# Performance work log

Hardware: AMD Instinct MI355X
Metric: run time of the kernel (lower is better)

Reference implementation:

```python
import numpy as np
import jax
import jax.numpy as jnp
from jax import lax

D_MODEL = 1024
BATCH = 4
SEQ = 8192
DEPTH = 1

HEAD_DIM = 64
NSA_HEADS = 8
NSA_KV_HEADS = 2
NSA_GROUP = NSA_HEADS // NSA_KV_HEADS
MOBA_HEADS = 8
D_NSA = NSA_HEADS * HEAD_DIM
D_NSA_KV = NSA_KV_HEADS * HEAD_DIM
D_MOBA = MOBA_HEADS * HEAD_DIM
D_MIX = D_NSA + D_MOBA
N_NSA_BRANCHES = 3
ROPE_THETA = 500000.0
ROPE_DIM = HEAD_DIM // 4
CMP_BLOCK = 32
CMP_STRIDE = 16
CMP_HIDDEN = 4 * HEAD_DIM
SEL_BLOCK = 64
SEL_TOPK = 16
WINDOW = 512
NSA_Q_CHUNK = 64
MOBA_BLOCK = 256
MOBA_TOPK = 3
MOBA_Q_CHUNK = 32
LN_EPS = 1e-5
DEEPNORM_ALPHA = (2.0 * DEPTH) ** 0.25
DEEPNORM_BETA = (8.0 * DEPTH) ** -0.25
NEG_BIG = -1e30
POS_BIG = 1e30

PROJ_SIZES = (D_NSA, D_NSA_KV, D_NSA_KV, D_NSA_KV, D_NSA_KV, D_NSA_KV, D_NSA_KV,
              N_NSA_BRANCHES * NSA_HEADS, D_NSA, D_MOBA, D_MOBA, D_MOBA, D_MOBA)
VALUE_SLOTS = (2, 4, 6, 11)
D_PROJ = sum(PROJ_SIZES)
PROJ_OFFSETS = tuple(int(o) for o in np.cumsum(PROJ_SIZES)[:-1])


def rope_tables(T):
    inv_freq = ROPE_THETA ** (-jnp.arange(0, ROPE_DIM, 2, dtype=jnp.float32) / ROPE_DIM)
    ang = jnp.arange(T, dtype=jnp.float32)[:, None] * inv_freq[None, :]
    return jnp.cos(ang), jnp.sin(ang)


def partial_rope(x, cos, sin):
    half = ROPE_DIM // 2
    xr = x[..., :ROPE_DIM].astype(jnp.float32)
    x1, x2 = xr[..., :half], xr[..., half:]
    c = cos[None, :, None, :]
    s = sin[None, :, None, :]
    rot = jnp.concatenate([x1 * c - x2 * s, x2 * c + x1 * s], axis=-1).astype(x.dtype)
    return jnp.concatenate([rot, x[..., ROPE_DIM:]], axis=-1)


def masked_softmax(s, mask):
    s = jnp.where(mask, s.astype(jnp.float32), NEG_BIG)
    m = jnp.max(s, axis=-1, keepdims=True)
    e = jnp.where(mask, jnp.exp(s - m), 0.0)
    d = jnp.sum(e, axis=-1, keepdims=True)
    return e / jnp.where(d > 0, d, 1.0)


def layer_norm(h, gain, bias):
    hf = h.astype(jnp.float32)
    mu = jnp.mean(hf, axis=-1, keepdims=True)
    var = jnp.mean(jnp.square(hf - mu), axis=-1, keepdims=True)
    y = (hf - mu) * lax.rsqrt(var + LN_EPS) * gain.astype(jnp.float32) + bias.astype(jnp.float32)
    return y.astype(h.dtype)


def gather_blocks(blocks, idx):
    return jax.vmap(jax.vmap(lambda bl, ix: bl[ix]))(blocks, idx)


def compress(kv, pos, w1, b1, w2):
    B, T, G, d = kv.shape
    n_per = CMP_BLOCK // CMP_STRIDE
    nc0 = T // CMP_STRIDE
    nc = nc0 - n_per + 1
    ch = kv.reshape(B, nc0, CMP_STRIDE, G, d)
    blocks = jnp.concatenate([ch[:, i:i + nc] for i in range(n_per)], axis=2)
    blocks = blocks + pos[None, None, :, None, :]
    flat = blocks.transpose(0, 3, 1, 2, 4).reshape(B, G, nc, CMP_BLOCK * d)
    return jax.nn.silu(flat @ w1 + b1) @ w2


def nsa_attention(q, k_cmp, v_cmp, k_slc, v_slc, k_win, v_win, gate_logits,
                  cmp_pos_k, cmp_w1_k, cmp_b1_k, cmp_w2_k,
                  cmp_pos_v, cmp_w1_v, cmp_b1_v, cmp_w2_v, cos, sin):
    B, T = q.shape[0], q.shape[1]
    G, R, d = NSA_KV_HEADS, NSA_GROUP, HEAD_DIM
    scale = d ** -0.5

    def to_groups(a):
        return a.reshape(B, T, G, R, d).transpose(0, 2, 3, 1, 4)

    q_raw = to_groups(q)
    q_rot = to_groups(partial_rope(q, cos, sin))

    kc = compress(k_cmp, cmp_pos_k, cmp_w1_k, cmp_b1_k, cmp_w2_k)
    vc = compress(v_cmp, cmp_pos_v, cmp_w1_v, cmp_b1_v, cmp_w2_v)
    nc = kc.shape[2]
    ns = T // SEL_BLOCK
    ks = partial_rope(k_slc, cos, sin).transpose(0, 2, 1, 3).reshape(B, G, ns, SEL_BLOCK, d)
    vs = v_slc.transpose(0, 2, 1, 3).reshape(B, G, ns, SEL_BLOCK, d)
    pad = ((0, 0), (0, 0), (WINDOW, 0), (0, 0))
    kw = jnp.pad(partial_rope(k_win, cos, sin).transpose(0, 2, 1, 3), pad)
    vw = jnp.pad(v_win.transpose(0, 2, 1, 3), pad)
    gates = jax.nn.sigmoid(gate_logits.astype(jnp.float32)).reshape(B, T, G, R, N_NSA_BRANCHES)
    gates = gates.transpose(0, 2, 3, 1, 4)

    c_start = jnp.arange(nc)[:, None] * CMP_STRIDE
    s_start = jnp.arange(ns)[None, :] * SEL_BLOCK
    overlap = ((c_start < s_start + SEL_BLOCK) & (c_start + CMP_BLOCK > s_start)).astype(jnp.float32)
    cmp_end = jnp.arange(nc) * CMP_STRIDE + CMP_BLOCK - 1
    n_sel = min(SEL_TOPK, ns)
    Qc = NSA_Q_CHUNK
    blk_ids = jnp.arange(ns)

    def chunk(c):
        s0 = c * Qc
        t = s0 + jnp.arange(Qc)
        qr = lax.dynamic_slice_in_dim(q_rot, s0, Qc, axis=3)
        qn = lax.dynamic_slice_in_dim(q_raw, s0, Qc, axis=3)
        g = lax.dynamic_slice_in_dim(gates, s0, Qc, axis=3)

        sc = jnp.einsum('bghqd,bgcd->bghqc', qn, kc) * scale
        pc = masked_softmax(sc, cmp_end[None, :] <= t[:, None])
        o_cmp = jnp.einsum('bghqc,bgcd->bghqd', pc.astype(vc.dtype), vc)

        imp = jnp.einsum('bghqc,cs->bgqs', pc, overlap)
        qblk = (t // SEL_BLOCK)[:, None]
        forced = (blk_ids[None, :] == 0) | (blk_ids[None, :] == qblk) | (blk_ids[None, :] == qblk - 1)
        imp = jnp.where(forced, POS_BIG, jnp.where(blk_ids[None, :] > qblk, NEG_BIG, imp))
        _, idx = lax.top_k(imp, n_sel)
        gk = gather_blocks(ks, idx)
        gv = gather_blocks(vs, idx)
        kpos = idx[..., None] * SEL_BLOCK + jnp.arange(SEL_BLOCK)
        ms = (kpos <= t[None, None, :, None, None]).reshape(B, G, 1, Qc, n_sel * SEL_BLOCK)
        ss = jnp.einsum('bghqd,bgqnld->bghqnl', qr, gk) * scale
        ps = masked_softmax(ss.reshape(B, G, R, Qc, n_sel * SEL_BLOCK), ms)
        ps = ps.reshape(ss.shape).astype(gv.dtype)
        o_slc = jnp.einsum('bghqnl,bgqnld->bghqd', ps, gv)

        kwin = lax.dynamic_slice_in_dim(kw, s0, Qc + WINDOW, axis=2)
        vwin = lax.dynamic_slice_in_dim(vw, s0, Qc + WINDOW, axis=2)
        kpos_w = (s0 - WINDOW + jnp.arange(Qc + WINDOW))[None, :]
        mw = (kpos_w <= t[:, None]) & (kpos_w > t[:, None] - WINDOW) & (kpos_w >= 0)
        sw = jnp.einsum('bghqd,bgkd->bghqk', qr, kwin) * scale
        pw = masked_softmax(sw, mw).astype(vwin.dtype)
        o_win = jnp.einsum('bghqk,bgkd->bghqd', pw, vwin)

        o = g[..., 0:1] * o_cmp + g[..., 1:2] * o_slc + g[..., 2:3] * o_win
        return o.astype(q.dtype)

    out = lax.map(chunk, jnp.arange(T // Qc))
    return out.transpose(1, 0, 4, 2, 3, 5).reshape(B, T, D_NSA)


def moba_attention(q, k, v, cos, sin):
    B, T = q.shape[0], q.shape[1]
    H, d, MB = MOBA_HEADS, HEAD_DIM, MOBA_BLOCK
    scale = d ** -0.5
    nb = max(-(-T // MB), 2)
    Tp = nb * MB
    pad = ((0, 0), (0, Tp - T), (0, 0), (0, 0))
    qp = jnp.pad(partial_rope(q, cos, sin), pad).transpose(0, 2, 1, 3)
    kp = jnp.pad(partial_rope(k, cos, sin), pad).transpose(0, 2, 1, 3)
    vp = jnp.pad(v, pad).transpose(0, 2, 1, 3)
    kb = kp.reshape(B, H, nb, MB, d)
    vb = vp.reshape(B, H, nb, MB, d)
    kmean = jnp.mean(kb.astype(jnp.float32), axis=3)
    k_top = min(MOBA_TOPK, nb - 1)
    Qc = MOBA_Q_CHUNK
    blk_ids = jnp.arange(nb)

    def chunk(c):
        s0 = c * Qc
        own = s0 // MB
        t = s0 + jnp.arange(Qc)
        qc = lax.dynamic_slice_in_dim(qp, s0, Qc, axis=2)
        sg = jnp.einsum('bhqd,bhnd->bhqn', qc.astype(jnp.float32), kmean)
        sg = jnp.where(blk_ids < own, sg, NEG_BIG)
        _, idx = lax.top_k(sg, k_top)
        valid = idx < own
        gk = gather_blocks(kb, idx)
        gv = gather_blocks(vb, idx)
        sp = jnp.einsum('bhqd,bhqnld->bhqnl', qc, gk).reshape(B, H, Qc, k_top * MB)
        mp = jnp.broadcast_to(valid[..., None], (B, H, Qc, k_top, MB)).reshape(B, H, Qc, k_top * MB)
        ko = lax.dynamic_slice_in_dim(kp, own * MB, MB, axis=2)
        vo = lax.dynamic_slice_in_dim(vp, own * MB, MB, axis=2)
        so = jnp.einsum('bhqd,bhld->bhql', qc, ko)
        mo = jnp.broadcast_to((own * MB + jnp.arange(MB))[None, :] <= t[:, None], so.shape)
        s = jnp.concatenate([sp, so], axis=-1) * scale
        m = jnp.concatenate([mp, mo], axis=-1)
        p = masked_softmax(s, m).astype(v.dtype)
        pp = p[..., :k_top * MB].reshape(B, H, Qc, k_top, MB)
        o = jnp.einsum('bhqnl,bhqnld->bhqd', pp, gv) + jnp.einsum('bhql,bhld->bhqd', p[..., k_top * MB:], vo)
        return o.astype(q.dtype)

    out = lax.map(chunk, jnp.arange(Tp // Qc))
    return out.transpose(1, 0, 3, 2, 4).reshape(B, Tp, D_MOBA)[:, :T]


def hybrid_layer(x, w_in, cmp_pos_k, cmp_w1_k, cmp_b1_k, cmp_w2_k,
                 cmp_pos_v, cmp_w1_v, cmp_b1_v, cmp_w2_v, w_out, ln_gain, ln_bias, cos, sin):
    B, T, _ = x.shape
    proj = x @ w_in
    (nsa_q, nsa_kc, nsa_vc, nsa_ks, nsa_vs, nsa_kw, nsa_vw, nsa_g, nsa_z,
     moba_q, moba_k, moba_v, moba_z) = jnp.split(proj, list(PROJ_OFFSETS), axis=-1)

    def heads(a, h):
        return a.reshape(B, T, h, HEAD_DIM)

    y_nsa = nsa_attention(heads(nsa_q, NSA_HEADS),
                          heads(nsa_kc, NSA_KV_HEADS), heads(nsa_vc, NSA_KV_HEADS),
                          heads(nsa_ks, NSA_KV_HEADS), heads(nsa_vs, NSA_KV_HEADS),
                          heads(nsa_kw, NSA_KV_HEADS), heads(nsa_vw, NSA_KV_HEADS),
                          nsa_g, cmp_pos_k, cmp_w1_k, cmp_b1_k, cmp_w2_k,
                          cmp_pos_v, cmp_w1_v, cmp_b1_v, cmp_w2_v, cos, sin)
    y_moba = moba_attention(heads(moba_q, MOBA_HEADS), heads(moba_k, MOBA_HEADS),
                            heads(moba_v, MOBA_HEADS), cos, sin)
    y = jnp.concatenate([y_nsa * jax.nn.silu(nsa_z), y_moba * jax.nn.silu(moba_z)], axis=-1)
    sub = y @ w_out
    return layer_norm(DEEPNORM_ALPHA * x + sub, ln_gain, ln_bias)


def setup_inputs(seed: int = 0) -> dict:
    key = jax.random.key(seed)
    ks = jax.random.split(key, 13)
    f32 = jnp.float32
    col_scale = np.ones((D_PROJ,), np.float32)
    starts = (0,) + PROJ_OFFSETS
    for slot in VALUE_SLOTS:
# ... rest of the reference not shown
```

## Files before the change

kernel.hip:

```cpp
#include <hip/hip_runtime.h>
#include <hip/hip_cooperative_groups.h>
#include <cstdio>
#include <cstdint>
namespace cg = cooperative_groups;
#define DI __device__ __forceinline__
namespace pg8 {
#define PG8_LAS __attribute__((address_space(3)))
typedef unsigned short bf16_t;
typedef short bf16x8 __attribute__((ext_vector_type(8)));
typedef float f32x4 __attribute__((ext_vector_type(4)));
typedef unsigned u32x4 __attribute__((ext_vector_type(4)));
constexpr int BM = 256, BK = 64, HALF = 128, HTB = HALF * BK * 2  , STAGE_BYTES = 8 * HTB, NXCD = 8, WGM = 8;

__host__ __device__ __forceinline__ int lds_byte(int r, int c) { const int st = (r >> 4) * 2 + (c >> 5), rr = r & 15, cc = c & 31, ob = rr * 64 + cc * 2; return st * 1024 + (ob ^ (((ob >> 9) & 1) << 5)); }
__host__ __device__ __forceinline__ void stage_rc(int b, int& R, int& C) { const int st = b / 1024, sb = b % 1024, swz = sb ^ (((sb >> 9) & 1) << 5); R = (st >> 1) * 16 + swz / 64; C = (st & 1) * 32 + (swz % 64) / 2; }
__host__ __device__ __forceinline__ int perm32(int rho) { const int n = rho >> 4, i = rho & 15; return 8 * (i >> 2) + 4 * n + (i & 3); }

struct Unit { int pm, pn; };
struct Gemm { const bf16_t* A; const bf16_t* Bt; int M, N, K; };

struct StaticOrder {
    int nM, nN, nwg, G, c;
    __host__ __device__ void init(int M, int N, int G_, int c_) { nM = M / BM; nN = N / BM; nwg = nM * nN; G = G_; c = c_; }
    __host__ __device__ bool next(int i, Unit& u) const {
// ... 350 lines not shown
    const float mt = mask_scale(p0, p1, klo, khi, hi);
    const float mn = fmaxf(m, mt), alpha = __builtin_amdgcn_exp2f(m - mn); m = mn;
    float s = 0.f;
#pragma unroll
    for (int r = 0; r < 16; ++r) s += __builtin_amdgcn_exp2f(p0[r] - mn) + __builtin_amdgcn_exp2f(p1[r] - mn);
    l = l * alpha + s;
}
DI void tile_final(lcptr slot, const bf16x8 (&qr)[4], int klo, int khi, float m, float inv, f32x16 (&o)[2], float& carry, LAS float* imp_row  , bool writer, int lane, int r32, int hi) {
    f32x16 p0, p1; qk_tile(p0, p1, slot, qr, r32, hi);
    (void)mask_scale(p0, p1, klo, khi, hi);
#pragma unroll
    for (int r = 0; r < 16; ++r) { p0[r] = __builtin_amdgcn_exp2f(p0[r] - m) * inv; p1[r] = __builtin_amdgcn_exp2f(p1[r] - m) * inv; }
    float y3[8];
#pragma unroll
    for (int x = 0; x < 4; ++x) { y3[x] = xhalf(p0[4 * x + 3]); y3[4 + x] = xhalf(p1[4 * x + 3]); }
#pragma unroll
    for (int x = 0; x < 8; ++x) {
        const float bs = (x < 4) ? (p0[4 * x] + p0[4 * x + 1]) + (p0[4 * x + 2] + p0[4 * x + 3]) : (p1[4 * (x - 4)] + p1[4 * (x - 4) + 1]) + (p1[4 * (x - 4) + 2] + p1[4 * (x - 4) + 3]);
        const float prev = (x == 0) ? carry : y3[x == 0 ? 0 : x - 1];
        float v = bs + (hi ? y3[x] : prev);
        v += __shfl_xor(v, 1); v += __shfl_xor(v, 2);
        if (writer) imp_row[2 * x + hi] = v;
    }
    carry = y3[7];
    pv_tile(o, slot + 8192, p0, p1, lane, hi);
}
struct AP {
    unsigned char* ws;
#define AP_PTR(name, T_, off) DI T_* name() const { return (T_*)(ws + (off)); }
    AP_PTR(QN, const bf16_t, 80ull << 20) AP_PTR(QR, const bf16_t, 112ull << 20) AP_PTR(KCC, const bf16_t, (2ull << 20) + 256 * 1024) AP_PTR(VCC, const bf16_t, (2ull << 20) + 768 * 1024)
    AP_PTR(KS, const bf16_t, 160ull << 20) AP_PTR(VS, const bf16_t, 168ull << 20) AP_PTR(KW, const bf16_t, 176ull << 20) AP_PTR(VW, const bf16_t, 184ull << 20)
    AP_PTR(ZS, const bf16_t, 192ull << 20) AP_PTR(MQ, const bf16_t, 256ull << 20) AP_PTR(MK, const bf16_t, 288ull << 20) AP_PTR(MV, const bf16_t, 320ull << 20)
    AP_PTR(GT, const float, 352ull << 20) AP_PTR(KM, const float, 2ull << 20) AP_PTR(Y, bf16_t, 16ull << 20)
#undef AP_PTR
};
#define TILE_LOOP(NT, KPTR_EXPR, VPTR_EXPR, NEEDV, BOUNDS_STMT, COMPUTE_STMT) \
  { u32x4 kr_ = {0u, 0u, 0u, 0u}, vr_ = {0u, 0u, 0u, 0u}; \
    { const int i = 0; (void)i; stage_load(KPTR_EXPR, VPTR_EXPR, wid, lane, kr_, vr_, NEEDV); } \
    stage_write(lds, wid, lane, kr_, vr_, NEEDV); __syncthreads(); \
    const int nt_ = (NT); \
    for (int i_ = 0; i_ < nt_; ++i_) { \
      const bool more_ = i_ + 1 < nt_; \
      if (more_) { const int i = i_ + 1; (void)i; stage_load(KPTR_EXPR, VPTR_EXPR, wid, lane, kr_, vr_, NEEDV); } \
      { const int i = i_; (void)i; lcptr slot = lds + (i_ & 1) * 16384; int klo, khi; BOUNDS_STMT; COMPUTE_STMT; } \
      if (more_) stage_write(lds + ((i_ + 1) & 1) * 16384, wid, lane, kr_, vr_, NEEDV); \
      __syncthreads(); } }
DI void zero2(f32x16 (&o)[2]) {
#pragma unroll
    for (int r = 0; r < 16; ++r) { o[0][r] = 0.f; o[1][r] = 0.f; }
}
DI void load_q(bf16x8 (&qr)[4], const bf16_t* qrow, int hi) {
#pragma unroll
    for (int d0 = 0; d0 < 4; ++d0) qr[d0] = *(const bf16x8*)(qrow + 16 * d0 + 8 * hi);
}
DI float bf_lo(unsigned w) { return __uint_as_float(w << 16); }
DI float bf_hi(unsigned w) { return __uint_as_float(w & 0xffff0000u); }
DI void write_y(const f32x16 (&o)[2], float scale, const bf16_t* zrow, bf16_t* yrow, int hi) {
#pragma unroll
    for (int dh = 0; dh < 2; ++dh)
#pragma unroll
        for (int gq = 0; gq < 4; ++gq) {
            const int d = 32 * dh + 8 * gq + 4 * hi;
            const u32x2 z = *(const u32x2*)(zrow + d);
            u32x2 w; w.x = pg8::cvtpk(o[dh][4 * gq] * scale * bf_lo(z.x), o[dh][4 * gq + 1] * scale * bf_hi(z.x)); w.y = pg8::cvtpk(o[dh][4 * gq + 2] * scale * bf_lo(z.y), o[dh][4 * gq + 3] * scale * bf_hi(z.y));
            *(u32x2*)(yrow + d) = w;
        }
// ... 41 lines not shown
                const unsigned long long lt = (1ull << lane) - 1ull;
                const int r0 = __popcll(e0 & lt), r1 = __popcll(e0) + __popcll(e1 & lt);
                m0 = gg0 | __ballot(k0 == lo && r0 < need); m1 = gg1 | __ballot(k1 == lo && r1 < need);
            }
            s0 = m0 | 1ull; s1 = m1;
            if (c - 1 < 64) s0 |= 1ull << (c - 1); else s1 |= 1ull << (c - 65);
            if (c < 64) s0 |= 1ull << c; else s1 |= 1ull << (c - 64);
        }
        if (lane == 0) { LAS unsigned* sp = selb + (8 * wid + q2) * 4; sp[0] = (unsigned)s0; sp[1] = (unsigned)(s0 >> 32); sp[2] = (unsigned)s1; sp[3] = (unsigned)(s1 >> 32); }
    }
    const unsigned sb0 = selb[(8 * wid + qi) * 4 + 0], sb1 = selb[(8 * wid + qi) * 4 + 1], sb2 = selb[(8 * wid + qi) * 4 + 2], sb3 = selb[(8 * wid + qi) * 4 + 3];
    load_q(qr, P.QR() + qoff, hi);
    const bf16_t* ks = P.KS() + (size_t)(b * 2 + g) * SEQ * 64; const bf16_t* vs = P.VS() + (size_t)(b * 2 + g) * SEQ * 64;
    float mneg = 0.f; bool has = false; l = 0.f; zero2(o);
    TILE_LOOP(c + 1, ks + (size_t)i * 4096, vs + (size_t)i * 4096, true,
              { klo = 0; const unsigned w = i < 32 ? sb0 : i < 64 ? sb1 : i < 96 ? sb2 : sb3; khi = (i == c) ? (tq - 64 * c) : (((w >> (i & 31)) & 1u) ? 63 : -1); },
              tile_online2(slot, qr, klo, khi, mneg, has, l, o, lane, r32, hi));
    l += xhalf(l);
    { const float f = l > 0.f ? g1 / l : 0.f;
#pragma unroll
      for (int r = 0; r < 16; ++r) { otl[r * 512] += f * o[0][r]; otl[(16 + r) * 512] += f * o[1][r]; } }
    const bf16_t* kw = P.KW() + (size_t)(b * 2 + g) * SEQ * 64; const bf16_t* vw = P.VW() + (size_t)(b * 2 + g) * SEQ * 64;
    const int j0 = c > 8 ? c - 8 : 0;
    mneg = 0.f; has = false; l = 0.f; zero2(o);
    TILE_LOOP(c - j0 + 1, kw + (size_t)(j0 + i) * 4096, vw + (size_t)(j0 + i) * 4096, true,
              { const int base = 64 * (j0 + i); klo = tq - 511 - base; khi = tq - base; },
              tile_online2(slot, qr, klo, khi, mneg, has, l, o, lane, r32, hi));
    l += xhalf(l);
    { const float f = l > 0.f ? g2 / l : 0.f;
#pragma unroll
      for (int r = 0; r < 16; ++r) { o[0][r] = otl[r * 512] + f * o[0][r]; o[1][r] = otl[(16 + r) * 512] + f * o[1][r]; } }
    write_y(o, 1.0f, P.ZS() + row * 1024 + H * 64, P.Y() + row * 1024 + H * 64, hi);
}
DI void moba_item(const AP& P, lptr lds, int b, int h, int own, int wid, int lane, int tid) {
    const int r32 = lane & 31, hi = lane >> 5;
    const int tq = 256 * own + 32 * wid + r32;
    const size_t hb = (size_t)(b * 8 + h) * SEQ * 64;
    const size_t row = (size_t)b * SEQ + tq;
    bf16x8 qr[4]; load_q(qr, P.MQ() + hb + (size_t)tq * 64, hi);
    unsigned bits = 0u;
    if (own <= 3) bits = (1u << own) - 1u;
    else {
        { const int j = tid >> 4, d4 = (tid & 15) * 4;
          const f32x4 km = *(const f32x4*)(P.KM() + ((size_t)(b * 8 + h) * 32 + j) * 64 + d4);
          const unsigned h01 = pg8::cvtpk(km[0], km[1]), h23 = pg8::cvtpk(km[2], km[3]);
          const unsigned l01 = pg8::cvtpk(km[0] - bf_lo(h01), km[1] - bf_hi(h01)), l23 = pg8::cvtpk(km[2] - bf_lo(h23), km[3] - bf_hi(h23));
          const int off = (d4 >> 3) * 1024 + j * 16 + (d4 & 7) * 2;
          *(LAS u32x2*)(lds + off) = (u32x2){h01, h23}; *(LAS u32x2*)(lds + 16384 + off) = (u32x2){l01, l23}; }
        __syncthreads();
        f32x16 sg;
#pragma unroll
        for (int r = 0; r < 16; ++r) sg[r] = 0.f;
        { lcptr kb = lds + hi * 1024 + r32 * 16;
#pragma unroll
          for (int d0 = 0; d0 < 4; ++d0) { const bf16x8 a = *(const LAS bf16x8*)(kb + d0 * 2048), a2 = *(const LAS bf16x8*)(kb + 16384 + d0 * 2048); sg = MFMA32(a, qr[d0], sg); sg = MFMA32(a2, qr[d0], sg); } }
#pragma unroll
        for (int r = 0; r < 16; ++r) if (crow(r, hi) >= own) sg[r] = -INFINITY;
#pragma unroll
        for (int rd = 0; rd < 3; ++rd) {
            float best = sg[0]; int bj = crow(0, hi);
#pragma unroll
            for (int r = 1; r < 16; ++r) if (sg[r] > best) { best = sg[r]; bj = crow(r, hi); }
            const float ob = xhalf(best); const int oj = __shfl_xor(bj, 32);
            if (ob > best || (ob == best && oj < bj)) { best = ob; bj = oj; }
            if (best > -INFINITY) bits |= 1u << bj;
#pragma unroll
            for (int r = 0; r < 16; ++r) if (crow(r, hi) == bj) sg[r] = -INFINITY;
        }
        __syncthreads();
    }
    const bf16_t* mk = P.MK() + hb; const bf16_t* mv = P.MV() + hb;
    float mneg = 0.f, l = 0.f; bool has = false; f32x16 o[2]; zero2(o);
    TILE_LOOP(4 * (own + 1), mk + (size_t)i * 4096, mv + (size_t)i * 4096, true,
              { const int j = i >> 2; klo = 0; khi = (j < own) ? (((bits >> j) & 1u) ? 63 : -1) : (tq - 64 * i); },
              tile_online2(slot, qr, klo, khi, mneg, has, l, o, lane, r32, hi));
    l += xhalf(l);
    write_y(o, l > 0.f ? 1.0f / l : 0.f, P.ZS() + row * 1024 + 512 + h * 64, P.Y() + row * 1024 + 512 + h * 64, hi);
}
}
using att::lptr; using att::lcptr;
using pg8::bf16_t; using pg8::bf16x8; using pg8::u32x4; using pg8::f32x4;
constexpr int NWAVES = 8, NTHREADS = 512;
constexpr int BATCH = 4, T = 8192, DM = 1024, M = BATCH * T;
constexpr int NPROJ = 4096;
constexpr float LN_EPS = 1e-5f;
constexpr size_t MiB = 1u << 20;
constexpr size_t WS_CTL = 0;
constexpr size_t WS_ROPE = 1 * MiB;
constexpr size_t WS_B1P = WS_ROPE + 512 * 1024;
constexpr size_t WS_KM = 2 * MiB;
constexpr size_t WS_KCC = WS_KM + 256 * 1024;
constexpr size_t WS_VCC = WS_KCC + 512 * 1024;
constexpr size_t WS_W2T = WS_VCC + 512 * 1024;
constexpr size_t WS_W1T = 4 * MiB;
constexpr size_t WS_WOT = 6 * MiB;
constexpr size_t WS_WT = 8 * MiB;
constexpr size_t WS_XB = 16 * MiB;
constexpr size_t WS_Y = WS_XB;
constexpr size_t WS_QN = 80 * MiB, WS_QR = 112 * MiB;
constexpr size_t WS_KC = 144 * MiB, WS_VC = 152 * MiB, WS_KS = 160 * MiB, WS_VS = 168 * MiB, WS_KW = 176 * MiB, WS_VW = 184 * MiB;
constexpr size_t WS_ZS = 192 * MiB;
constexpr size_t WS_MQ = 256 * MiB, WS_MK = 288 * MiB, WS_MV = 320 * MiB;
constexpr size_t WS_GT = 352 * MiB;
constexpr size_t WS_END = 356 * MiB;
constexpr int LDS_BYTES = 136192;
constexpr int LDS_MISC = 135168;
constexpr int CW_BAR = 1024;

static_assert(WS_QN == (80ull << 20) && WS_QR == (112ull << 20) && WS_KCC == (2ull << 20) + 256 * 1024 && WS_VCC == (2ull << 20) + 768 * 1024 && WS_KS == (160ull << 20) && WS_VS == (168ull << 20) && WS_KW == (176ull << 20) && WS_VW == (184ull << 20) && WS_ZS == (192ull << 20) && WS_MQ == (256ull << 20) && WS_MK == (288ull << 20) && WS_MV == (320ull << 20) && WS_GT == (352ull << 20) && WS_KM == (2ull << 20) && WS_Y == (16ull << 20) && WS_KC == (144ull << 20) && WS_VC == (152ull << 20) && WS_ROPE == (1ull << 20), "AP / EpiProj offsets");
struct Args { const float* in[13]; float* out; unsigned char* ws; int ph_lo, ph_hi; };

DI unsigned pk2(float lo, float hi) { return pg8::cvtpk(lo, hi); }
template <class Map> DI void transpose_item(const float* W, int ldw, Map srccol, bf16_t* WT, int K, LAS float* scr, int kb, int nb, int lane) {
    const int k0 = 64 * kb, n0 = 32 * nb; const int sc = srccol(n0 + (lane & 31));
#pragma unroll 8
    for (int i = 0; i < 32; ++i) { const int kk = 2 * i + (lane >> 5); scr[kk * 33 + (lane & 31)] = sc >= 0 ? W[(size_t)(k0 + kk) * ldw + sc] : 0.f; }
    asm volatile("s_waitcnt lgkmcnt(0)" ::: "memory");
    const int c = lane & 7;
#pragma unroll
    for (int j = 0; j < 4; ++j) { const int n = (lane >> 3) + 8 * j; const LAS float* s = scr + (8 * c) * 33 + n;
        u32x4 o; o.x = pk2(s[0 * 33], s[1 * 33]); o.y = pk2(s[2 * 33], s[3 * 33]); o.z = pk2(s[4 * 33], s[5 * 33]); o.w = pk2(s[6 * 33], s[7 * 33]);
        *(u32x4*)(WT + (size_t)(n0 + n) * K + k0 + 8 * c) = o; }
    asm volatile("s_waitcnt lgkmcnt(0)" ::: "memory");
}
struct MapIdent { DI int operator()(int n) const { return n; } };
struct MapProj { DI int operator()(int n) const { return n < 1280 ? n : n < 3840 ? n + 24 : n < 3864 ? n - 2560 : -1; } };
DI float wave_sum(float v) {
#pragma unroll
    for (int o = 1; o < 64; o <<= 1) v += __shfl_xor(v, o);
    return v;
}
DI void sincos_d(double a, double& s, double& c) {
    const double q = __builtin_rint(a * 0.63661977236758134308);
    double r = __builtin_fma(-q, 1.57079632679489655800e+00, a); r = __builtin_fma(-q, 6.12323399573676603587e-17, r);
    const double r2 = r * r;
    double ps = -1.0 / 1307674368000.0; ps = ps * r2 + 1.0 / 6227020800.0; ps = ps * r2 - 1.0 / 39916800.0; ps = ps * r2 + 1.0 / 362880.0; ps = ps * r2 - 1.0 / 5040.0; ps = ps * r2 + 1.0 / 120.0; ps = ps * r2 - 1.0 / 6.0; ps = ps * r2 * r + r;
    double pc = 1.0 / 20922789888000.0; pc = pc * r2 - 1.0 / 87178291200.0; pc = pc * r2 + 1.0 / 479001600.0; pc = pc * r2 - 1.0 / 3628800.0; pc = pc * r2 + 1.0 / 40320.0; pc = pc * r2 - 1.0 / 720.0; pc = pc * r2 + 1.0 / 24.0; pc = pc * r2 - 0.5; pc = pc * r2 + 1.0;
    const int qi = (int)((long long)q & 3);
    s = (qi == 0) ? ps : (qi == 1) ? pc : (qi == 2) ? -ps : -pc;
    c = (qi == 0) ? pc : (qi == 1) ? -ps : (qi == 2) ? -pc : ps;
}
#define XB_TMO      128
// ... 40 lines not shown
    __syncthreads();
    if (threadIdx.x == 0) {
        unsigned* bar = b.bar;
        __builtin_amdgcn_s_waitcnt(0);
        unsigned nloc = b.st[0], nx = b.st[1];
        if (nloc == 0u) { xcd_barrier_complete(bar, b.x, nloc, nx); b.st[0] = nloc; b.st[1] = nx; }
        const unsigned old = xb_add(&bar[XB_XSUB(b.x)], 1u);
        const unsigned gen = old / nloc;
        if (old + 1u == (gen + 1u) * nloc) {
            __builtin_amdgcn_fence(__ATOMIC_RELEASE, "agent");
            asm volatile("s_waitcnt vmcnt(0)" ::: "memory");
            const unsigned og = xb_add(&bar[XB_TOP], 1u);
            const unsigned tg = og / nx;
            if (og + 1u == (tg + 1u) * nx) xb_add(&bar[XB_TOPGEN], 1u);
            else XB_SPIN(xb_ld(&bar[XB_TOPGEN]) == tg, bar);
            __builtin_amdgcn_fence(__ATOMIC_ACQUIRE, "agent");
            xb_add(&bar[XB_XGEN(b.x)], 1u);
            asm volatile("s_waitcnt vmcnt(0)" ::: "memory");
        } else {
            XB_SPIN(xb_ld(&bar[XB_XGEN(b.x)]) == gen, bar);
            __builtin_amdgcn_fence(__ATOMIC_ACQUIRE, "agent");
            asm volatile("s_waitcnt vmcnt(0)" ::: "memory");
        }
    }
    __syncthreads();
}

struct Frame { lptr lds; int tid, lane, wave, G, bx; };

DI void p0_prep(const Args& a, const Frame& F) {
    unsigned char* ws = a.ws;
    LAS float* scr = (LAS float*)(F.lds + F.wave * 16384);
    const int gw = F.bx * NWAVES + F.wave, NGW = F.G * NWAVES;
    if (F.bx == 0) { for (int i = F.tid; i < CW_BAR + XCD_BAR_WORDS; i += NTHREADS) ((unsigned*)(ws + WS_CTL))[i] = 0u; }
    constexpr int I0 = 16 * 128, I1 = 16 * 32, I2 = 32 * 8, I3 = 4 * 2, I4 = 128;
    constexpr int NITEMS = I0 + I1 + 2 * I2 + 2 * I3 + I4;
    for (int it = gw; it < NITEMS; it += NGW) {
        int r = it;
        if (r < I0) { transpose_item(a.in[1], 3864, MapProj(), (bf16_t*)(ws + WS_WT), 1024, scr, r / 128, r % 128, F.lane); continue; } r -= I0;
        if (r < I1) { transpose_item(a.in[10], 1024, MapIdent(), (bf16_t*)(ws + WS_WOT), 1024, scr, r / 32, r % 32, F.lane); continue; } r -= I1;
        if (r < 2 * I2) { const int kv = r / I2; r %= I2; transpose_item(a.in[kv ? 7 : 3], 256, MapIdent(), (bf16_t*)(ws + WS_W1T) + (size_t)kv * 256 * 2048, 2048, scr, r / 8, r % 8, F.lane); continue; } r -= 2 * I2;
        if (r < 2 * I3) { const int kv = r / I3; r %= I3; transpose_item(a.in[kv ? 9 : 5], 64, MapIdent(), (bf16_t*)(ws + WS_W2T) + (size_t)kv * 64 * 256, 256, scr, r / 2, r % 2, F.lane); continue; } r -= 2 * I3;
        {
            float* pp = (float*)(ws + WS_B1P) + (size_t)r * 512;
#pragma unroll
            for (int e = 0; e < 8; ++e) { const int idx = e * 64 + F.lane, kv = idx >> 8, n = idx & 255; const float* pos = a.in[kv ? 6 : 2]; const float* w1 = a.in[kv ? 7 : 3];
                float s = 0.f;
#pragma unroll
                for (int k = 0; k < 16; ++k) s += pos[16 * r + k] * w1[(size_t)(16 * r + k) * 256 + n];
                pp[idx] = s; }
        }
    }
    { const f32x4* x4 = (const f32x4*)a.in[0]; u32x4* xb = (u32x4*)(ws + WS_XB); const size_t n8 = (size_t)M * DM / 8, stride = (size_t)F.G * NTHREADS;
      for (size_t i = (size_t)F.bx * NTHREADS + F.tid; i < n8; i += stride) { const f32x4 v0 = x4[2 * i], v1 = x4[2 * i + 1]; u32x4 o; o.x = pk2(v0[0], v0[1]); o.y = pk2(v0[2], v0[3]); o.z = pk2(v1[0], v1[1]); o.w = pk2(v1[2], v1[3]); xb[i] = o; } }
    { float* rp = (float*)(ws + WS_ROPE);
      for (int i = F.bx * NTHREADS + F.tid; i < T * 8; i += F.G * NTHREADS) { const int t = i >> 3, f = i & 7;
          const float invf = f == 0 ? 1.0f : f == 1 ? 0.19392274f : f == 2 ? 0.03760603f : f == 3 ? 0.0072926646f : f == 4 ? 0.0014142136f : f == 5 ? 0.0002742482f : f == 6 ? 5.318296e-05f : 1.0313386e-05f;
          const float ang = (float)t * invf; double s, c; sincos_d((double)ang, s, c);
          rp[t * 16 + f] = (float)c; rp[t * 16 + 8 + f] = (float)s; } }
}
DI void p2_compress_item(const Args& a, const Frame& F, int item) {
    unsigned char* ws = a.ws;
    const int kv = item >> 6, bg = (item >> 3) & 7, ib = item & 7;
    const bf16_t* src = (const bf16_t*)(ws + (kv ? WS_VC : WS_KC)) + (size_t)bg * T * 64;
    const bf16_t* w1t = (const bf16_t*)(ws + WS_W1T) + (size_t)kv * 256 * 2048;
    const bf16_t* w2t = (const bf16_t*)(ws + WS_W2T) + (size_t)kv * 64 * 256;
    bf16_t* dst = (bf16_t*)(ws + (kv ? WS_VCC : WS_KCC)) + (size_t)bg * 512 * 64;
// ... 49 lines not shown
    const int gw = F.bx * NWAVES + F.wave, NGW = F.G * NWAVES;
    const f32x4* gn = (const f32x4*)a.in[11] + F.lane; const f32x4* bs = (const f32x4*)a.in[12] + F.lane;
    for (int r = gw; r < M; r += NGW) {
        f32x4* xr = (f32x4*)(a.out + (size_t)r * DM) + F.lane; f32x4 v[4]; float s = 0.f;
#pragma unroll
        for (int j = 0; j < 4; ++j) { v[j] = xr[64 * j]; s += (v[j][0] + v[j][1]) + (v[j][2] + v[j][3]); }
        const float mean = wave_sum(s) * (1.0f / DM); float s2 = 0.f;
#pragma unroll
        for (int j = 0; j < 4; ++j) { v[j] = v[j] - mean; s2 += (v[j][0] * v[j][0] + v[j][1] * v[j][1]) + (v[j][2] * v[j][2] + v[j][3] * v[j][3]); }
        const float rstd = 1.0f / sqrtf(wave_sum(s2) * (1.0f / DM) + LN_EPS);
#pragma unroll
        for (int j = 0; j < 4; ++j) xr[64 * j] = v[j] * rstd * gn[64 * j] + bs[64 * j];
    }
}
__global__ void __launch_bounds__(NTHREADS, 2) hymba_fwd(Args args) {
    extern __shared__ __attribute__((aligned(16))) unsigned char lds_raw[];
    cg::grid_group grid = cg::this_grid();
    Frame F; F.lds = (lptr)lds_raw; F.tid = threadIdx.x; F.lane = F.tid & 63; F.wave = __builtin_amdgcn_readfirstlane(F.tid >> 6); F.G = gridDim.x; F.bx = blockIdx.x;
    unsigned char* ws = args.ws;
    const int lo = args.ph_lo, hi = args.ph_hi;
    if (F.tid < 2) ((LAS unsigned*)(F.lds + LDS_MISC))[F.tid] = 0u;
    __syncthreads();
    XcdBarrier xbar; xbar.bar = nullptr; xbar.x = 0; xbar.st = nullptr;
#define IN(k) (lo <= (k) && (k) < hi)
#define SEAM(k) do { if (IN(k) && IN((k) + 1)) { if ((k) == 0 || !USE_XCD_BARRIER) grid.sync(); else xcd_barrier(xbar); } } while (0)
#ifndef USE_XCD_BARRIER
#define USE_XCD_BARRIER 1
#endif
#ifndef REPEAT_MASK
#define REPEAT_MASK 0
#endif
#define NREP(k) (((REPEAT_MASK) >> (k)) & 1 ? 2 : 1)
    for (int rep = 0; rep < NREP(0); ++rep) { if (rep) { if (USE_XCD_BARRIER) xcd_barrier(xbar); else grid.sync(); }
#ifndef SKIP_P0
    if (IN(0)) { p0_prep(args, F); }
#endif
    }
    SEAM(0);
    if (USE_XCD_BARRIER && IN(0) && IN(1)) xbar = xcd_barrier_post((unsigned*)(ws + WS_CTL) + CW_BAR, (volatile LAS unsigned*)(F.lds + LDS_MISC));
    for (int rep = 0; rep < NREP(1); ++rep) { if (rep) { if (USE_XCD_BARRIER) xcd_barrier(xbar); else grid.sync(); }
#ifndef SKIP_P1
    if (IN(1)) {
        pg8::Gemm g{(const bf16_t*)(ws + WS_XB), (const bf16_t*)(ws + WS_WT), M, NPROJ, DM}; pg8::StaticOrder S; S.init(M, NPROJ, F.G, F.bx);
        pg8::EpiProj E{ws};
        pg8::gemm_phase<pg8::EpiProj, pg8::StaticOrder, true, true>((PG8_LAS unsigned char*)F.lds, g, S, E);
    }
#endif
    }
    SEAM(1);
    for (int rep = 0; rep < NREP(2); ++rep) { if (rep) { if (USE_XCD_BARRIER) xcd_barrier(xbar); else grid.sync(); }
#ifndef SKIP_P2
    if (IN(2)) {
        for (int it = F.bx; it < 128; it += F.G) p2_compress_item(args, F, it);
        const int gw = ((F.bx + F.G - 128 % F.G) % F.G) * NWAVES + F.wave;
        for (int it = gw; it < 1024; it += F.G * NWAVES) p2_kmean_item(args, F, it);
    }
#endif
    }
    SEAM(2);
    for (int rep = 0; rep < NREP(3); ++rep) { if (rep) { if (USE_XCD_BARRIER) xcd_barrier(xbar); else grid.sync(); }
#ifndef SKIP_P3
    if (IN(3)) {
        att::AP P{ws};
#ifdef PROBE_ZERO_Y
        { u32x4* yb = (u32x4*)(ws + WS_Y); const size_t n8 = (size_t)M * DM / 8; for (size_t i = (size_t)F.bx * NTHREADS + F.tid; i < n8; i += (size_t)F.G * NTHREADS) yb[i] = (u32x4){0u, 0u, 0u, 0u}; }
#else
        unsigned* qctr = (unsigned*)(ws + WS_CTL) + rep;
        LAS unsigned* qw = (LAS unsigned*)(F.lds + 66560);
        for (;;) {
            if (F.tid == 0) *qw = atomicAdd(qctr, 1u);
            __syncthreads();
            const unsigned n = *qw;
            __syncthreads();
            if (n >= 2048u) break;
            const unsigned k = n >> 1;
            if ((n & 1u) == 0u) { const int c = 127 - (int)(k >> 3), bg = (int)(k & 7);
#ifndef SKIP_NSA
 att::nsa_item(P, F.lds, bg >> 1, bg & 1, c, F.wave, F.lane);
#endif
 }
            else { const int own = 31 - (int)(k >> 5), bh = (int)(k & 31);
#ifndef SKIP_MOBA
 att::moba_item(P, F.lds, bh >> 3, bh & 7, own, F.wave, F.lane, F.tid);
#endif
 }
        }
#endif
    }
#endif
    }
    SEAM(3);
    for (int rep = 0; rep < NREP(4); ++rep) { if (rep) { if (USE_XCD_BARRIER) xcd_barrier(xbar); else grid.sync(); }
#ifndef SKIP_P4
    if (IN(4)) {
        pg8::Gemm g{(const bf16_t*)(ws + WS_Y), (const bf16_t*)(ws + WS_WOT), M, DM, DM}; pg8::StaticOrder S; S.init(M, DM, F.G, F.bx);
        pg8::EpiOut E{args.in[0], args.out, 1.189207115002721f};
        pg8::gemm_phase<pg8::EpiOut, pg8::StaticOrder, true, true>((PG8_LAS unsigned char*)F.lds, g, S, E);
    }
#endif
    SEAM(4);
    if (IN(5)) p5_ln(args, F);
    }
#undef IN
#undef SEAM
}
#ifndef N_LAUNCHES
#define N_LAUNCHES 1
#endif
extern "C" void kernel_launch(void* const* d_in, const int* in_sizes, int n_in, void* d_out, int out_size, void* d_ws, size_t ws_size, hipStream_t stream) {
    static int grid = 0;
    if (grid == 0) {
        if (n_in != 13 || in_sizes[0] != M * DM || out_size != M * DM || ws_size < WS_END) { fprintf(stderr, "kernel_launch: unexpected shapes (n_in %d, in0 %d, out %d, ws %zu)\n", n_in, n_in > 0 ? in_sizes[0] : -1, out_size, ws_size); grid = -1; return; }
        int dev = 0, cus = 0, per_cu = 0;
        (void)hipGetDevice(&dev); (void)hipDeviceGetAttribute(&cus, hipDeviceAttributeMultiprocessorCount, dev);
        if (hipFuncSetAttribute((const void*)hymba_fwd, hipFuncAttributeMaxDynamicSharedMemorySize, LDS_BYTES) != hipSuccess) { fprintf(stderr, "kernel_launch: hipFuncSetAttribute failed\n"); grid = -1; return; }
        if (hipOccupancyMaxActiveBlocksPerMultiprocessor(&per_cu, (const void*)hymba_fwd, NTHREADS, LDS_BYTES) != hipSuccess || per_cu < 1) { fprintf(stderr, "kernel_launch: occupancy query failed (%d)\n", per_cu); (void)hipGetLastError(); per_cu = 1; }
        grid = cus * (per_cu < 1 ? 1 : 1);
    }
    if (grid < 0) return;
    Args a{};
    for (int i = 0; i < 13; ++i) a.in[i] = (const float*)d_in[i];
    a.out = (float*)d_out; a.ws = (unsigned char*)d_ws;
#if N_LAUNCHES == 1
    a.ph_lo = 0; a.ph_hi = 6;
    void* kargs[] = {&a};
    hipError_t e = hipLaunchCooperativeKernel((const void*)hymba_fwd, dim3(grid), dim3(NTHREADS), kargs, LDS_BYTES, stream);
    if (e != hipSuccess) fprintf(stderr, "cooperative launch failed: %s (grid %d)\n", hipGetErrorString(e), grid);
#else
    for (int p = 0; p < 6; ++p) { a.ph_lo = p; a.ph_hi = p + 1; hipLaunchKernelGGL(hymba_fwd, dim3(grid), dim3(NTHREADS), LDS_BYTES, stream, a); }
#endif
}
```

Before: 1.624 ms.

## Split MoBA into select, key-block-centric past attention, and merge phases

MoBA attention is restructured into three phases. A selection phase writes, for each past key block, a list of the queries that chose it. A past phase then processes each key block once across all the queries that selected it, writing partial outputs and softmax statistics. A final phase merges those partials with the causal own-block attention, running alongside NSA. This replaces per-query-chunk gathering, which used to re-stream every past block including unselected ones, with one K/V load per block shared by its selecting queries. The cost is two extra grid barriers, atomics, and partial-result traffic through a larger workspace.

Measured after the change: 1.545 ms. 1.05x faster.

```diff
diff --git a/kernel.hip b/kernel.hip
--- a/kernel.hip
+++ b/kernel.hip
@@ -406,6 +406,7 @@
     AP_PTR(KS, const bf16_t, 160ull << 20) AP_PTR(VS, const bf16_t, 168ull << 20) AP_PTR(KW, const bf16_t, 176ull << 20) AP_PTR(VW, const bf16_t, 184ull << 20)
     AP_PTR(ZS, const bf16_t, 192ull << 20) AP_PTR(MQ, const bf16_t, 256ull << 20) AP_PTR(MK, const bf16_t, 288ull << 20) AP_PTR(MV, const bf16_t, 320ull << 20)
     AP_PTR(GT, const float, 352ull << 20) AP_PTR(KM, const float, 2ull << 20) AP_PTR(Y, bf16_t, 16ull << 20)
+    AP_PTR(CNT, unsigned, 32768) AP_PTR(LIST, unsigned, 356ull << 20) AP_PTR(PO, bf16_t, 388ull << 20) AP_PTR(PML, float, 484ull << 20)
 #undef AP_PTR
 };
 #define TILE_LOOP(NT, KPTR_EXPR, VPTR_EXPR, NEEDV, BOUNDS_STMT, COMPUTE_STMT) \
@@ -513,17 +514,16 @@
       for (int r = 0; r < 16; ++r) { o[0][r] = otl[r * 512] + f * o[0][r]; o[1][r] = otl[(16 + r) * 512] + f * o[1][r]; } }
     write_y(o, 1.0f, P.ZS() + row * 1024 + H * 64, P.Y() + row * 1024 + H * 64, hi);
 }
-DI void moba_item(const AP& P, lptr lds, int b, int h, int own, int wid, int lane, int tid) {
+constexpr int LCAP = 8192;
+DI void moba_select_item(const AP& P, lptr lds, int b, int h, int own, int wid, int lane, int tid) {
     const int r32 = lane & 31, hi = lane >> 5;
-    const int tq = 256 * own + 32 * wid + r32;
-    const size_t hb = (size_t)(b * 8 + h) * SEQ * 64;
-    const size_t row = (size_t)b * SEQ + tq;
-    bf16x8 qr[4]; load_q(qr, P.MQ() + hb + (size_t)tq * 64, hi);
+    const int tq = 256 * own + 32 * wid + r32, bh = b * 8 + h;
     unsigned bits = 0u;
     if (own <= 3) bits = (1u << own) - 1u;
     else {
+        bf16x8 qr[4]; load_q(qr, P.MQ() + ((size_t)bh * SEQ + tq) * 64, hi);
         { const int j = tid >> 4, d4 = (tid & 15) * 4;
-          const f32x4 km = *(const f32x4*)(P.KM() + ((size_t)(b * 8 + h) * 32 + j) * 64 + d4);
+          const f32x4 km = *(const f32x4*)(P.KM() + ((size_t)bh * 32 + j) * 64 + d4);
           const unsigned h01 = pg8::cvtpk(km[0], km[1]), h23 = pg8::cvtpk(km[2], km[3]);
           const unsigned l01 = pg8::cvtpk(km[0] - bf_lo(h01), km[1] - bf_hi(h01)), l23 = pg8::cvtpk(km[2] - bf_lo(h23), km[3] - bf_hi(h23));
           const int off = (d4 >> 3) * 1024 + j * 16 + (d4 & 7) * 2;
@@ -550,11 +550,70 @@
         }
         __syncthreads();
     }
-    const bf16_t* mk = P.MK() + hb; const bf16_t* mv = P.MV() + hb;
+    unsigned* cnt = P.CNT() + bh * 32; unsigned* list = P.LIST() + (size_t)bh * 32 * LCAP;
+    for (int j = 0; j < own; ++j) {
+        const bool sel = (hi == 0) && ((bits >> j) & 1u);
+        const unsigned long long mask = __ballot(sel);
+        if (mask) {
+            const int first = __ffsll((long long)mask) - 1;
+            unsigned base = 0u;
+            if (lane == first) base = atomicAdd(cnt + j, (unsigned)__popcll(mask));
+            base = __shfl(base, first);
+            if (sel) list[(size_t)j * LCAP + base + __popcll(mask & ((1ull << lane) - 1ull))] = ((unsigned)tq << 2) | (unsigned)__popc(bits & ((1u << j) - 1u));
+        }
+    }
+}
+DI void moba_past_item(const AP& P, lptr lds, int bhj, int g, int wid, int lane) {
+    const int r32 = lane & 31, hi = lane >> 5, bh = bhj >> 5, j = bhj & 31;
+    const unsigned cnt = P.CNT()[bhj], idx = 256u * g + 32u * wid + r32;
+    const bool valid = idx < cnt;
+    const unsigned e = P.LIST()[(size_t)bhj * LCAP + (valid ? idx : 256u * g)];
+    const int tq = (int)(e >> 2), slot = (int)(e & 3u);
+    bf16x8 qr[4]; load_q(qr, P.MQ() + ((size_t)bh * SEQ + tq) * 64, hi);
+    const bf16_t* mk = P.MK() + ((size_t)bh * SEQ + 256 * j) * 64; const bf16_t* mv = P.MV() + ((size_t)bh * SEQ + 256 * j) * 64;
     float mneg = 0.f, l = 0.f; bool has = false; f32x16 o[2]; zero2(o);
-    TILE_LOOP(4 * (own + 1), mk + (size_t)i * 4096, mv + (size_t)i * 4096, true,
-              { const int j = i >> 2; klo = 0; khi = (j < own) ? (((bits >> j) & 1u) ? 63 : -1) : (tq - 64 * i); },
-              tile_online2(slot, qr, klo, khi, mneg, has, l, o, lane, r32, hi));
+    TILE_LOOP(4, mk + (size_t)i * 4096, mv + (size_t)i * 4096, true, { klo = 0; khi = valid ? 63 : -1; }, tile_online2(slot, qr, klo, khi, mneg, has, l, o, lane, r32, hi));
+    l += xhalf(l);
+    if (valid) {
+        const size_t prow = ((size_t)bh * SEQ + tq) * 3 + slot;
+        bf16_t* po = P.PO() + prow * 64;
+#pragma unroll
+        for (int dh = 0; dh < 2; ++dh)
+#pragma unroll
+            for (int gq = 0; gq < 4; ++gq) { u32x2 w; w.x = pg8::cvtpk(o[dh][4 * gq], o[dh][4 * gq + 1]); w.y = pg8::cvtpk(o[dh][4 * gq + 2], o[dh][4 * gq + 3]); *(u32x2*)(po + 32 * dh + 8 * gq + 4 * hi) = w; }
+        if (hi == 0) { float* pm = (float*)P.PML() + prow * 2; pm[0] = -mneg; pm[1] = l; }
+    }
+}
+DI void moba_own_item(const AP& P, lptr lds, int b, int h, int own, int wid, int lane) {
+    const int r32 = lane & 31, hi = lane >> 5;
+    const int tq = 256 * own + 32 * wid + r32, bh = b * 8 + h;
+    const size_t hb = (size_t)bh * SEQ * 64;
+    const size_t row = (size_t)b * SEQ + tq;
+    bf16x8 qr[4]; load_q(qr, P.MQ() + hb + (size_t)tq * 64, hi);
+    float mneg = 0.f, l = 0.f; bool has = false; f32x16 o[2]; zero2(o);
+    const int np = own < 3 ? own : 3;
+    if (np > 0) {
+        const size_t prow = ((size_t)bh * SEQ + tq) * 3;
+        const float* pm = P.PML() + prow * 2;
+        float mm[3], ll[3];
+#pragma unroll
+        for (int s = 0; s < 3; ++s) { mm[s] = s < np ? pm[2 * s] : -INFINITY; ll[s] = s < np ? pm[2 * s + 1] : 0.f; }
+        const float mx = fmaxf(fmaxf(mm[0], mm[1]), mm[2]);
+        mneg = -mx; has = true;
+#pragma unroll
+        for (int s = 0; s < 3; ++s) if (s < np) {
+            const float w = __builtin_amdgcn_exp2f(mm[s] - mx);
+            if (hi == 0) l += ll[s] * w;
+            const bf16_t* po = P.PO() + (prow + s) * 64;
+#pragma unroll
+            for (int dh = 0; dh < 2; ++dh)
+#pragma unroll
+                for (int gq = 0; gq < 4; ++gq) { const u32x2 z = *(const u32x2*)(po + 32 * dh + 8 * gq + 4 * hi);
+                    o[dh][4 * gq] += w * bf_lo(z.x); o[dh][4 * gq + 1] += w * bf_hi(z.x); o[dh][4 * gq + 2] += w * bf_lo(z.y); o[dh][4 * gq + 3] += w * bf_hi(z.y); }
+        }
+    }
+    const bf16_t* mk = P.MK() + hb + (size_t)own * 256 * 64; const bf16_t* mv = P.MV() + hb + (size_t)own * 256 * 64;
+    TILE_LOOP(4, mk + (size_t)i * 4096, mv + (size_t)i * 4096, true, { klo = 0; khi = 32 * wid + r32 - 64 * i; }, tile_online2(slot, qr, klo, khi, mneg, has, l, o, lane, r32, hi));
     l += xhalf(l);
     write_y(o, l > 0.f ? 1.0f / l : 0.f, P.ZS() + row * 1024 + 512 + h * 64, P.Y() + row * 1024 + 512 + h * 64, hi);
 }
@@ -583,12 +642,16 @@
 constexpr size_t WS_ZS = 192 * MiB;
 constexpr size_t WS_MQ = 256 * MiB, WS_MK = 288 * MiB, WS_MV = 320 * MiB;
 constexpr size_t WS_GT = 352 * MiB;
-constexpr size_t WS_END = 356 * MiB;
+constexpr size_t WS_LIST = 356 * MiB;
+constexpr size_t WS_PO = 388 * MiB;
+constexpr size_t WS_PML = 484 * MiB;
+constexpr size_t WS_END = 490 * MiB;
+constexpr int CW_CNT = 8192;
 constexpr int LDS_BYTES = 136192;
 constexpr int LDS_MISC = 135168;
-constexpr int CW_BAR = 1024;
-
-static_assert(WS_QN == (80ull << 20) && WS_QR == (112ull << 20) && WS_KCC == (2ull << 20) + 256 * 1024 && WS_VCC == (2ull << 20) + 768 * 1024 && WS_KS == (160ull << 20) && WS_VS == (168ull << 20) && WS_KW == (176ull << 20) && WS_VW == (184ull << 20) && WS_ZS == (192ull << 20) && WS_MQ == (256ull << 20) && WS_MK == (288ull << 20) && WS_MV == (320ull << 20) && WS_GT == (352ull << 20) && WS_KM == (2ull << 20) && WS_Y == (16ull << 20) && WS_KC == (144ull << 20) && WS_VC == (152ull << 20) && WS_ROPE == (1ull << 20), "AP / EpiProj offsets");
+constexpr int CW_BAR = 1024; static_assert(1024 + 3456 <= 8192, "barrier words below the list counters");
+
+static_assert(WS_QN == (80ull << 20) && WS_QR == (112ull << 20) && WS_KCC == (2ull << 20) + 256 * 1024 && WS_VCC == (2ull << 20) + 768 * 1024 && WS_KS == (160ull << 20) && WS_VS == (168ull << 20) && WS_KW == (176ull << 20) && WS_VW == (184ull << 20) && WS_ZS == (192ull << 20) && WS_MQ == (256ull << 20) && WS_MK == (288ull << 20) && WS_MV == (320ull << 20) && WS_GT == (352ull << 20) && WS_KM == (2ull << 20) && WS_Y == (16ull << 20) && WS_KC == (144ull << 20) && WS_VC == (152ull << 20) && WS_ROPE == (1ull << 20) && WS_CTL + CW_CNT * 4 == 32768 && WS_LIST == (356ull << 20) && WS_PO == (388ull << 20) && WS_PML == (484ull << 20), "AP / EpiProj offsets");
 struct Args { const float* in[13]; float* out; unsigned char* ws; int ph_lo, ph_hi; };
 
 DI unsigned pk2(float lo, float hi) { return pg8::cvtpk(lo, hi); }
@@ -695,7 +758,7 @@
     unsigned char* ws = a.ws;
     LAS float* scr = (LAS float*)(F.lds + F.wave * 16384);
     const int gw = F.bx * NWAVES + F.wave, NGW = F.G * NWAVES;
-    if (F.bx == 0) { for (int i = F.tid; i < CW_BAR + XCD_BAR_WORDS; i += NTHREADS) ((unsigned*)(ws + WS_CTL))[i] = 0u; }
+    if (F.bx == 0) { for (int i = F.tid; i < CW_CNT + 1024; i += NTHREADS) ((unsigned*)(ws + WS_CTL))[i] = 0u; }
     constexpr int I0 = 16 * 128, I1 = 16 * 32, I2 = 32 * 8, I3 = 4 * 2, I4 = 128;
     constexpr int NITEMS = I0 + I1 + 2 * I2 + 2 * I3 + I4;
     for (int it = gw; it < NITEMS; it += NGW) {
@@ -811,39 +874,65 @@
 #endif
 #define NREP(k) (((REPEAT_MASK) >> (k)) & 1 ? 2 : 1)
     for (int rep = 0; rep < NREP(0); ++rep) { if (rep) { if (USE_XCD_BARRIER) xcd_barrier(xbar); else grid.sync(); }
-#ifndef SKIP_P0
     if (IN(0)) { p0_prep(args, F); }
-#endif
     }
     SEAM(0);
     if (USE_XCD_BARRIER && IN(0) && IN(1)) xbar = xcd_barrier_post((unsigned*)(ws + WS_CTL) + CW_BAR, (volatile LAS unsigned*)(F.lds + LDS_MISC));
     for (int rep = 0; rep < NREP(1); ++rep) { if (rep) { if (USE_XCD_BARRIER) xcd_barrier(xbar); else grid.sync(); }
-#ifndef SKIP_P1
     if (IN(1)) {
         pg8::Gemm g{(const bf16_t*)(ws + WS_XB), (const bf16_t*)(ws + WS_WT), M, NPROJ, DM}; pg8::StaticOrder S; S.init(M, NPROJ, F.G, F.bx);
         pg8::EpiProj E{ws};
         pg8::gemm_phase<pg8::EpiProj, pg8::StaticOrder, true, true>((PG8_LAS unsigned char*)F.lds, g, S, E);
     }
-#endif
     }
     SEAM(1);
     for (int rep = 0; rep < NREP(2); ++rep) { if (rep) { if (USE_XCD_BARRIER) xcd_barrier(xbar); else grid.sync(); }
-#ifndef SKIP_P2
     if (IN(2)) {
         for (int it = F.bx; it < 128; it += F.G) p2_compress_item(args, F, it);
         const int gw = ((F.bx + F.G - 128 % F.G) % F.G) * NWAVES + F.wave;
         for (int it = gw; it < 1024; it += F.G * NWAVES) p2_kmean_item(args, F, it);
     }
-#endif
     }
     SEAM(2);
-    for (int rep = 0; rep < NREP(3); ++rep) { if (rep) { if (USE_XCD_BARRIER) xcd_barrier(xbar); else grid.sync(); }
-#ifndef SKIP_P3
+    const att::AP P{ws};
     if (IN(3)) {
-        att::AP P{ws};
-#ifdef PROBE_ZERO_Y
-        { u32x4* yb = (u32x4*)(ws + WS_Y); const size_t n8 = (size_t)M * DM / 8; for (size_t i = (size_t)F.bx * NTHREADS + F.tid; i < n8; i += (size_t)F.G * NTHREADS) yb[i] = (u32x4){0u, 0u, 0u, 0u}; }
-#else
+        for (int it = F.bx; it < 1024; it += F.G) { const int own = it & 31, bh = it >> 5; if (own > 0) att::moba_select_item(P, F.lds, bh >> 3, bh & 7, own, F.wave, F.lane, F.tid); }
+    }
+    SEAM(3);
+    for (int rep = 0; rep < NREP(4); ++rep) { if (rep) { if (USE_XCD_BARRIER) xcd_barrier(xbar); else grid.sync(); }
+    if (IN(4)) {
+        LAS unsigned* pre = (LAS unsigned*)(F.lds + 70656);
+        LAS unsigned* qw = (LAS unsigned*)(F.lds + 66560);
+        if (F.wave == 0) {
+            const unsigned* cnt = P.CNT(); unsigned loc[16]; unsigned s = 0u;
+#pragma unroll
+            for (int k = 0; k < 16; ++k) { loc[k] = (cnt[16 * F.lane + k] + 255u) >> 8; s += loc[k]; }
+            unsigned inc = s;
+#pragma unroll
+            for (int o = 1; o < 64; o <<= 1) { const unsigned v = __shfl_up(inc, o); if (F.lane >= o) inc += v; }
+            unsigned run = inc - s;
+#pragma unroll
+            for (int k = 0; k < 16; ++k) { pre[16 * F.lane + k] = run; run += loc[k]; }
+            if (F.lane == 63) pre[1024] = run;
+        }
+        __syncthreads();
+        const unsigned ntot = pre[1024];
+        unsigned* qctr = (unsigned*)(ws + WS_CTL) + 8 + rep;
+        for (;;) {
+            if (F.tid == 0) *qw = atomicAdd(qctr, 1u);
+            __syncthreads();
+            const unsigned n = *qw;
+            __syncthreads();
+            if (n >= ntot) break;
+            int lo_ = 0, hi_ = 1024;
+            while (hi_ - lo_ > 1) { const int mid = (lo_ + hi_) >> 1; if (pre[mid] <= n) lo_ = mid; else hi_ = mid; }
+            att::moba_past_item(P, F.lds, lo_, (int)(n - pre[lo_]), F.wave, F.lane);
+        }
+    }
+    }
+    SEAM(4);
+    for (int rep = 0; rep < NREP(5); ++rep) { if (rep) { if (USE_XCD_BARRIER) xcd_barrier(xbar); else grid.sync(); }
+    if (IN(5)) {
         unsigned* qctr = (unsigned*)(ws + WS_CTL) + rep;
         LAS unsigned* qw = (LAS unsigned*)(F.lds + 66560);
         for (;;) {
@@ -852,33 +941,20 @@
             const unsigned n = *qw;
             __syncthreads();
             if (n >= 2048u) break;
-            const unsigned k = n >> 1;
-            if ((n & 1u) == 0u) { const int c = 127 - (int)(k >> 3), bg = (int)(k & 7);
-#ifndef SKIP_NSA
- att::nsa_item(P, F.lds, bg >> 1, bg & 1, c, F.wave, F.lane);
-#endif
- }
-            else { const int own = 31 - (int)(k >> 5), bh = (int)(k & 31);
-#ifndef SKIP_MOBA
- att::moba_item(P, F.lds, bh >> 3, bh & 7, own, F.wave, F.lane, F.tid);
-#endif
- }
-        }
-#endif
-    }
-#endif
-    }
-    SEAM(3);
-    for (int rep = 0; rep < NREP(4); ++rep) { if (rep) { if (USE_XCD_BARRIER) xcd_barrier(xbar); else grid.sync(); }
-#ifndef SKIP_P4
-    if (IN(4)) {
+            if (n < 1024u) { const int c = 127 - (int)(n >> 3), bg = (int)(n & 7); att::nsa_item(P, F.lds, bg >> 1, bg & 1, c, F.wave, F.lane); }
+            else { const unsigned k = n - 1024u; const int own = 31 - (int)(k >> 5), bh = (int)(k & 31); att::moba_own_item(P, F.lds, bh >> 3, bh & 7, own, F.wave, F.lane); }
+        }
+    }
+    }
+    SEAM(5);
+    for (int rep = 0; rep < NREP(6); ++rep) { if (rep) { if (USE_XCD_BARRIER) xcd_barrier(xbar); else grid.sync(); }
+    if (IN(6)) {
         pg8::Gemm g{(const bf16_t*)(ws + WS_Y), (const bf16_t*)(ws + WS_WOT), M, DM, DM}; pg8::StaticOrder S; S.init(M, DM, F.G, F.bx);
         pg8::EpiOut E{args.in[0], args.out, 1.189207115002721f};
         pg8::gemm_phase<pg8::EpiOut, pg8::StaticOrder, true, true>((PG8_LAS unsigned char*)F.lds, g, S, E);
     }
-#endif
-    SEAM(4);
-    if (IN(5)) p5_ln(args, F);
+    SEAM(6);
+    if (IN(7)) p5_ln(args, F);
     }
 #undef IN
 #undef SEAM
@@ -901,11 +977,11 @@
     for (int i = 0; i < 13; ++i) a.in[i] = (const float*)d_in[i];
     a.out = (float*)d_out; a.ws = (unsigned char*)d_ws;
 #if N_LAUNCHES == 1
-    a.ph_lo = 0; a.ph_hi = 6;
+    a.ph_lo = 0; a.ph_hi = 8;
     void* kargs[] = {&a};
     hipError_t e = hipLaunchCooperativeKernel((const void*)hymba_fwd, dim3(grid), dim3(NTHREADS), kargs, LDS_BYTES, stream);
     if (e != hipSuccess) fprintf(stderr, "cooperative launch failed: %s (grid %d)\n", hipGetErrorString(e), grid);
 #else
-    for (int p = 0; p < 6; ++p) { a.ph_lo = p; a.ph_hi = p + 1; hipLaunchKernelGGL(hymba_fwd, dim3(grid), dim3(NTHREADS), LDS_BYTES, stream, a); }
+    for (int p = 0; p < 8; ++p) { a.ph_lo = p; a.ph_hi = p + 1; hipLaunchKernelGGL(hymba_fwd, dim3(grid), dim3(NTHREADS), LDS_BYTES, stream, a); }
 #endif
 }
```
